# Optimization experiments

Measured on AMD Instinct MI355X. Metric: run time of the kernel, lower is better.

Reference implementation:

```python
import math
import jax
import jax.numpy as jnp
from jax import lax

D_MODEL = 2048
BATCH = 4
SEQ = 2048
DEPTH = 1
DEC_BATCH = 128
DEC_SEQ = 4
PAST_LEN = 2048
PAGE_SIZE = 128

N_HEADS = 16
N_KV_HEADS = 4
D_HEAD = 64
ATTN_W = N_HEADS * D_HEAD
KV_W = N_KV_HEADS * D_HEAD
IDX_HEADS = 8
D_IDX = 64
TOPK_MAX = 256
Q_BLOCK = 128
S5_W = D_MODEL // 2
S5_GROUP = 16
S5_GROUPS = S5_W // S5_GROUP
S5_STATE = 64
STEP_MIN = 0.001
STEP_MAX = 0.1
D_FF = 11 * D_MODEL // 4
CONV_W = 3
EPS = 1e-6
IN_SPLITS = (ATTN_W, KV_W, KV_W, IDX_HEADS * D_IDX, D_IDX, IDX_HEADS, S5_W, D_MODEL, D_MODEL)
IN_COLS = sum(IN_SPLITS)


def _rmsnorm(x, g):
    xf = x.astype(jnp.float32)
    y = xf * lax.rsqrt(jnp.mean(xf * xf, axis=-1, keepdims=True) + EPS) * g.astype(jnp.float32)
    return y.astype(x.dtype)


def _dsa_block(q, qi, wi, qpos, k, v, ki, kpos):
    b, t = q.shape[0], q.shape[1]
    k_sel = min(TOPK_MAX, k.shape[1] // 4)
    logits = jax.nn.relu(jnp.einsum('bthd,bsd->btsh', qi.astype(jnp.float32), ki.astype(jnp.float32)) * (D_IDX ** -0.5))
    score = jnp.einsum('btsh,bth->bts', logits, wi.astype(jnp.float32) * (IDX_HEADS ** -0.5))
    causal = kpos[None, :] <= qpos[:, None]
    score = jnp.where(causal[None], score, -jnp.inf)
    _, idx = lax.top_k(score, k_sel)
    valid = kpos[idx] <= qpos[None, :, None]
    gather = jax.vmap(lambda rows, ii: rows[ii])
    k_g = gather(k, idx).astype(jnp.float32)
    v_g = gather(v, idx).astype(jnp.float32)
    qg = q.reshape(b, t, N_KV_HEADS, N_HEADS // N_KV_HEADS, D_HEAD).astype(jnp.float32)
    s = jnp.einsum('btngd,btjnd->btngj', qg, k_g) * (D_HEAD ** -0.5)
    s = jnp.where(valid[:, :, None, None, :], s, -jnp.inf)
    p = jax.nn.softmax(s, axis=-1)
    o = jnp.einsum('btngj,btjnd->btngd', p, v_g)
    return o.reshape(b, t, ATTN_W).astype(q.dtype)


def _dsa_attend(q, qi, wi, qpos, k, v, ki, kpos):
    b, t = q.shape[0], q.shape[1]
    if t > Q_BLOCK and t % Q_BLOCK == 0:
        nb = t // Q_BLOCK

        def blocks(a):
            return jnp.moveaxis(a.reshape(b, nb, Q_BLOCK, *a.shape[2:]), 1, 0)

        out = lax.map(lambda args: _dsa_block(*args, k, v, ki, kpos),
                      (blocks(q), blocks(qi), blocks(wi), qpos.reshape(nb, Q_BLOCK)))
        return jnp.moveaxis(out, 0, 1).reshape(b, t, ATTN_W)
    return _dsa_block(q, qi, wi, qpos, k, v, ki, kpos)


def _lin_combine(left, right):
    a1, b1 = left
    a2, b2 = right
    return a2 * a1, a2 * b1 + b2


def _s5(u, x0_re, x0_im, a_re, a_im, log_step, b_re, b_im, c_re, c_im, d_skip):
    b, t = u.shape[0], u.shape[1]
    f32 = jnp.float32
    uf = u.astype(f32).reshape(b, t, S5_GROUPS, S5_GROUP)
    lam = lax.complex(a_re.astype(f32), a_im.astype(f32))
    step = jnp.exp(log_step.astype(f32))[:, None]
    lam_bar = jnp.exp(lam * step)
    b_bar = ((lam_bar - 1.0) / lam)[..., None] * lax.complex(b_re.astype(f32), b_im.astype(f32))
    bu = jnp.einsum('gpc,btgc->btgp', b_bar, uf.astype(jnp.complex64))
    x0 = lax.complex(x0_re.astype(f32), x0_im.astype(f32))
    bu = bu.at[:, 0].add(lam_bar[None] * x0)
    decay = jnp.broadcast_to(lam_bar, bu.shape)
    _, xs = lax.associative_scan(_lin_combine, (decay, bu), axis=1)
    c = lax.complex(c_re.astype(f32), c_im.astype(f32))
    y = jnp.real(jnp.einsum('gcp,btgp->btgc', c, xs)) + d_skip.astype(f32).reshape(S5_GROUPS, S5_GROUP) * uf
    last = xs[:, -1]
    return y.reshape(b, t, S5_W), jnp.real(last), jnp.imag(last)


def _conv_ffn(h, conv_state, w_up, conv_w, conv_b, w_down):
    t = h.shape[1]
    up = h @ w_up
    padded = jnp.concatenate([conv_state.astype(up.dtype), up], axis=1)
    mixed = conv_b
    for j in range(CONV_W):
        mixed = mixed + conv_w[j] * padded[:, j:j + t]
    gate, val = jnp.split(mixed, 2, axis=-1)
    out = (jax.nn.silu(gate) * val) @ w_down
    return out, padded[:, t:]


def _split_points():
    pts, acc = [], 0
    for w in IN_SPLITS[:-1]:
        acc += w
        pts.append(acc)
    return pts


def _layer(x, k_past, v_past, ki_past, s_re, s_im, conv_state, lp):
    (norm_mix, w_in, w_attn_proj, a_re, a_im, log_step, b_re, b_im, c_re, c_im, d_skip,
     w_glu, w_out, norm_ffn, w_up, conv_w, conv_b, w_down) = lp
    b, t = x.shape[0], x.shape[1]
    h = _rmsnorm(x, norm_mix)
    proj = h @ w_in
    q, k, v, qi, ki, wi, u, ga, gb = jnp.split(proj, _split_points(), axis=-1)
    q = q.reshape(b, t, N_HEADS, D_HEAD)
    k = k.reshape(b, t, N_KV_HEADS, D_HEAD)
    v = v.reshape(b, t, N_KV_HEADS, D_HEAD)
    qi = qi.reshape(b, t, IDX_HEADS, D_IDX)
    past = k_past.shape[1]
    k_all = jnp.concatenate([k_past.astype(k.dtype), k], axis=1)
    v_all = jnp.concatenate([v_past.astype(v.dtype), v], axis=1)
    ki_all = jnp.concatenate([ki_past.astype(ki.dtype), ki], axis=1)
    kpos = jnp.arange(past + t, dtype=jnp.int32)
    qpos = past + jnp.arange(t, dtype=jnp.int32)
    attn = _dsa_attend(q, qi, wi, qpos, k_all, v_all, ki_all, kpos)
    y_a = attn @ w_attn_proj
    s5_y, new_re, new_im = _s5(u, s_re, s_im, a_re, a_im, log_step, b_re, b_im, c_re, c_im, d_skip)
    z = jax.nn.gelu(s5_y).astype(x.dtype)
    glu_a, glu_g = jnp.split(z @ w_glu, 2, axis=-1)
    y_b = glu_a * jax.nn.sigmoid(glu_g)
    merged = jax.nn.sigmoid(ga) * y_a + jax.nn.sigmoid(gb) * y_b
    x = x + merged @ w_out
    ffn, new_conv = _conv_ffn(_rmsnorm(x, norm_ffn), conv_state, w_up, conv_w, conv_b, w_down)
    x = x + ffn
    return x, k, v, ki, new_re, new_im, new_conv


def setup_inputs(seed: int = 0) -> dict:
    key = jax.random.key(seed)
    ks = iter(jax.random.split(key, 40))
    f32 = jnp.float32

    def nrm(shape, scale):
        return jax.random.normal(next(ks), shape, f32) * scale

    n_pages = PAST_LEN // PAGE_SIZE
    n_pool = (DEC_BATCH * n_pages * 5) // 4
    page_table = jax.random.permutation(next(ks), n_pool)[:DEC_BATCH * n_pages].reshape(DEC_BATCH, n_pages).astype(jnp.int32)
    a_im_init = jnp.pi * jnp.arange(S5_STATE, dtype=f32)
    inp = {
        "x_prompt": nrm((BATCH, SEQ, D_MODEL), 1.0),
        "x_sample": nrm((DEC_BATCH, DEC_SEQ, D_MODEL), 1.0),
        "cache_k": nrm((DEPTH, n_pool, PAGE_SIZE, N_KV_HEADS, D_HEAD), 1.0),
        "cache_v": nrm((DEPTH, n_pool, PAGE_SIZE, N_KV_HEADS, D_HEAD), 1.0),
        "cache_kidx": nrm((DEPTH, n_pool, PAGE_SIZE, D_IDX), 1.0),
        "state_s5_re": nrm((DEPTH, DEC_BATCH, S5_GROUPS, S5_STATE), 0.3),
        "state_s5_im": nrm((DEPTH, DEC_BATCH, S5_GROUPS, S5_STATE), 0.3),
        "state_ffn_conv": nrm((DEPTH, DEC_BATCH, CONV_W - 1, 2 * D_FF), 1.0),
        "page_table": page_table,
        "norm_mix": 1.0 + nrm((DEPTH, D_MODEL), 0.02),
        "w_in": nrm((DEPTH, D_MODEL, IN_COLS), D_MODEL ** -0.5),
        "w_attn_proj": nrm((DEPTH, ATTN_W, D_MODEL), ATTN_W ** -0.5),
        "s5_a_re": -0.5 + nrm((DEPTH, S5_GROUPS, S5_STATE), 0.01),
        "s5_a_im": a_im_init + nrm((DEPTH, S5_GROUPS, S5_STATE), 0.01),
        "s5_log_step": jax.random.uniform(next(ks), (DEPTH, S5_GROUPS), f32, math.log(STEP_MIN), math.log(STEP_MAX)),
        "s5_b_re": nrm((DEPTH, S5_GROUPS, S5_STATE, S5_GROUP), (2 * S5_GROUP) ** -0.5),
        "s5_b_im": nrm((DEPTH, S5_GROUPS, S5_STATE, S5_GROUP), (2 * S5_GROUP) ** -0.5),
        "s5_c_re": nrm((DEPTH, S5_GROUPS, S5_GROUP, S5_STATE), (2 * S5_STATE) ** -0.5),
        "s5_c_im": nrm((DEPTH, S5_GROUPS, S5_GROUP, S5_STATE), (2 * S5_STATE) ** -0.5),
        "s5_d": nrm((DEPTH, S5_W), 1.0),
        "w_glu": nrm((DEPTH, S5_W, 2 * D_MODEL), S5_W ** -0.5),
        "w_out": nrm((DEPTH, D_MODEL, D_MODEL), D_MODEL ** -0.5),
        "norm_ffn": 1.0 + nrm((DEPTH, D_MODEL), 0.02),
        "w_up": nrm((DEPTH, D_MODEL, 2 * D_FF), D_MODEL ** -0.5),
        "conv_w": nrm((DEPTH, CONV_W, 2 * D_FF), CONV_W ** -0.5),
        "conv_b": nrm((DEPTH, 2 * D_FF), 0.02),
        "w_down": nrm((DEPTH, D_FF, D_MODEL), D_FF ** -0.5),
        "norm_final": 1.0 + nrm((D_MODEL,), 0.02),
    }
    return inp


def reference(x_prompt, x_sample, cache_k, cache_v, cache_kidx, state_s5_re, state_s5_im, state_ffn_conv,
              page_table, norm_mix, w_in, w_attn_proj, s5_a_re, s5_a_im, s5_log_step, s5_b_re, s5_b_im,
              s5_c_re, s5_c_im, s5_d, w_glu, w_out, norm_ffn, w_up, conv_w, conv_b, w_down, norm_final):
    xp, xs = x_prompt, x_sample
    bp, bs = xp.shape[0], xs.shape[0]
    kp_l, vp_l, kip_l, srp_l, sip_l, cp_l = [], [], [], [], [], []
    ks_l, vs_l, kis_l, srs_l, sis_l, cs_l = [], [], [], [], [], []
    for l in range(DEPTH):
        lp = (norm_mix[l], w_in[l], w_attn_proj[l], s5_a_re[l], s5_a_im[l], s5_log_step[l],
              s5_b_re[l], s5_b_im[l], s5_c_re[l], s5_c_im[l], s5_d[l], w_glu[l], w_out[l],
              norm_ffn[l], w_up[l], conv_w[l], conv_b[l], w_down[l])
        zk = jnp.zeros((bp, 0, N_KV_HEADS, D_HEAD), xp.dtype)
        zki = jnp.zeros((bp, 0, D_IDX), xp.dtype)
        zs = jnp.zeros((bp, S5_GROUPS, S5_STATE), jnp.float32)
        zc = jnp.zeros((bp, CONV_W - 1, 2 * D_FF), xp.dtype)
        xp, kp, vp, kip, srp, sip, cp = _layer(xp, zk, zk, zki, zs, zs, zc, lp)
        pk = cache_k[l][page_table].reshape(bs, -1, N_KV_HEADS, D_HEAD)
        pv = cache_v[l][page_table].reshape(bs, -1, N_KV_HEADS, D_HEAD)
        pki = cache_kidx[l][page_table].reshape(bs, -1, D_IDX)
        xs, ksm, vsm, kism, srs, sis, cs = _layer(xs, pk, pv, pki, state_s5_re[l], state_s5_im[l],
                                                 state_ffn_conv[l], lp)
        kp_l.append(kp); vp_l.append(vp); kip_l.append(kip); srp_l.append(srp); sip_l.append(sip); cp_l.append(cp)
        ks_l.append(ksm); vs_l.append(vsm); kis_l.append(kism); srs_l.append(srs); sis_l.append(sis); cs_l.append(cs)
    y_prompt = _rmsnorm(xp, norm_final)
    y_sample = _rmsnorm(xs, norm_final)
    return (y_prompt, y_sample,
            jnp.stack(kp_l), jnp.stack(vp_l), jnp.stack(kip_l), jnp.stack(srp_l), jnp.stack(sip_l), jnp.stack(cp_l),
            jnp.stack(ks_l), jnp.stack(vs_l), jnp.stack(kis_l), jnp.stack(srs_l), jnp.stack(sis_l), jnp.stack(cs_l))
```

## Files before the change

### kernel.hip

```cpp
#include <hip/hip_runtime.h>
#include <cstdio>
#include <cstdint>
namespace pg8 {
#define PG8_LAS __attribute__((address_space(3)))
typedef unsigned short bf16_t;
typedef short bf16x8 __attribute__((ext_vector_type(8)));
typedef float f32x4 __attribute__((ext_vector_type(4)));
typedef unsigned u32x4 __attribute__((ext_vector_type(4)));
typedef unsigned u32x2 __attribute__((ext_vector_type(2)));
constexpr int BM = 256, BK = 64, HALF = 128, HTB = HALF * BK * 2  , STAGE_BYTES = 8 * HTB, NXCD = 8, WGM = 8;
__host__ __device__ __forceinline__ int lds_byte(int r, int c) { const int st = (r >> 4) * 2 + (c >> 5), rr = r & 15, cc = c & 31, ob = rr * 64 + cc * 2; return st * 1024 + (ob ^ (((ob >> 9) & 1) << 5)); }
__host__ __device__ __forceinline__ void stage_rc(int b, int& R, int& C) { const int st = b / 1024, sb = b % 1024, swz = sb ^ (((sb >> 9) & 1) << 5); R = (st >> 1) * 16 + swz / 64; C = (st & 1) * 32 + (swz % 64) / 2; }
__host__ __device__ __forceinline__ int perm32(int rho) { const int n = rho >> 4, i = rho & 15; return 8 * (i >> 2) + 4 * n + (i & 3); }

struct Unit { int pm, pn, kofs; };
struct Gemm { const bf16_t* A; const bf16_t* Bt; int lda, ldb, K; };

struct StaticOrder {
    int nM, nN, nwg, G, c;
    __host__ __device__ void init(int M, int N, int G_, int c_) { nM = M / BM; nN = N / BM; nwg = nM * nN; G = G_; c = c_; }
    __host__ __device__ bool next(int i, Unit& u) const {
        const long L = (long)i * G + c; if (L >= nwg) return false;
        int wgid = (int)L; { const int q = nwg / NXCD, r = nwg % NXCD, xcd = wgid % NXCD, off = wgid / NXCD; wgid = (xcd < r ? xcd * (q + 1) : r * (q + 1) + (xcd - r) * q) + off; }
        const int nig = WGM * nN, gid = wgid / nig, fm = gid * WGM, gsz = (nM - fm) < WGM ? (nM - fm) : WGM;
// ... 437 lines not shown
        if ((++sp & 255u) == 0u) { if (xb_ld(&bar[XB_TMO])) break; if (sp > XB_SPIN_CAP) { atomicAdd(&bar[XB_TMO], 1u); break; } }
    }
    nloc = mine > 0u ? mine : 1u; nx = cnt > 0u ? cnt : 1u;
}
__device__ __forceinline__ void xcd_barrier(const XcdBarrier& b) {
    asm volatile("s_waitcnt vmcnt(0)" ::: "memory");
    __syncthreads();
    if (threadIdx.x == 0) {
        unsigned* bar = b.bar;
        __builtin_amdgcn_s_waitcnt(0);
        unsigned nloc = b.st[0], nx = b.st[1];
        if (nloc == 0u) { xcd_barrier_complete(bar, b.x, nloc, nx); b.st[0] = nloc; b.st[1] = nx; }
        const unsigned old = xb_add(&bar[XB_XSUB(b.x)], 1u);
        const unsigned gen = old / nloc;
        if (old + 1u == (gen + 1u) * nloc) {
            __builtin_amdgcn_fence(__ATOMIC_RELEASE, "agent");
            asm volatile("s_waitcnt vmcnt(0)" ::: "memory");
            const unsigned og = xb_add(&bar[XB_TOP], 1u);
            const unsigned tg = og / nx;
            if (og + 1u == (tg + 1u) * nx) xb_add(&bar[XB_TOPGEN], 1u);
            else XB_SPIN(xb_ld(&bar[XB_TOPGEN]) == tg, bar);
            __builtin_amdgcn_fence(__ATOMIC_ACQUIRE, "agent");
            xb_add(&bar[XB_XGEN(b.x)], 1u);
            asm volatile("s_waitcnt vmcnt(0)" ::: "memory");
        } else {
            XB_SPIN(xb_ld(&bar[XB_XGEN(b.x)]) == gen, bar);
            __builtin_amdgcn_fence(__ATOMIC_ACQUIRE, "agent");
            asm volatile("s_waitcnt vmcnt(0)" ::: "memory");
        }
    }
    __syncthreads();
}

struct Args { const void* in[28]; float* out; unsigned char* ws; int ph_lo, ph_hi, li, qoff; };
struct Frame {
    LAS unsigned char* lds;
    volatile LAS unsigned* MISC;
    gu32* ctl;
    int tid, lane, wave, vcu, G;
    const void* const* in; float* out; unsigned char* ws;
};
#define INF(k) ((const float*)F.in[k])
#define WSP(T, off) ((T*)(F.ws + (off)))
__device__ __forceinline__ float wave_sum(float v) {
#pragma unroll
    for (int o = 1; o < 64; o <<= 1) v += __shfl_xor(v, o);
    return v;
}
__device__ __forceinline__ int queue_pop(Frame& F, int q) {
    __syncthreads();
    if (F.tid == 0) F.MISC[16] = __hip_atomic_fetch_add(F.ctl + CW_QUEUE + 64 * q, 1u, RLX_AGENT);
    __syncthreads();
    return (int)F.MISC[16];
}

using pg8::Unit;
#define EPI_ARGS const f32x4 (&acc)[2][2][4][2], const Unit& u, int wr, int wc, int fr, int fq
__device__ __forceinline__ v4u pack8(f32x4 a, f32x4 b) { v4u w; w.x = pk2(a[0], a[1]); w.y = pk2(a[2], a[3]); w.z = pk2(b[0], b[1]); w.w = pk2(b[2], b[3]); return w; }
__device__ __forceinline__ void unpack8(v4u w, f32x4& a, f32x4& b) { a = (f32x4){bflo(w.x), bfhi(w.x), bflo(w.y), bfhi(w.y)}; b = (f32x4){bflo(w.z), bfhi(w.z), bflo(w.w), bfhi(w.w)}; }
__device__ __forceinline__ f32x4 sig4(f32x4 v) { return (f32x4){sigmoidf_(v[0]), sigmoidf_(v[1]), sigmoidf_(v[2]), sigmoidf_(v[3])}; }

struct EpiIn {
    static constexpr bool PERM = true, AFTER_DRAIN = false;
    bf16 *Q, *KB, *VB, *QI, *KI, *U, *SGA, *SGB; float* WI; const float* RS0; float* out;
    __device__ __forceinline__ void operator()(EPI_ARGS) const {
        const int row0 = u.pm * 256 + wr * 64 + fr, cl = wc * 32 + 8 * fq, pn = u.pn;
        if (pn < 4 || pn == 6 || pn == 7 || (pn >= 9 && pn < 13)) {
// ... 35 lines not shown
struct EpiGlu {
    static constexpr bool PERM = true, AFTER_DRAIN = false;
    const bf16* SGB; bf16* MRG;
    __device__ __forceinline__ void operator()(EPI_ARGS) const {
        const int row0 = u.pm * 256 + wr * 64 + fr, col = u.pn * 128 + wc * 32 + 8 * fq;
#pragma unroll
        for (int ai = 0; ai < 2; ++ai)
#pragma unroll
            for (int m = 0; m < 4; ++m) { const size_t off = (size_t)(row0 + ai * 128 + m * 16) * 2048 + col; f32x4 g0, g1; unpack8(*(const v4u*)(SGB + off), g0, g1);
                const f32x4 y0 = acc[ai][0][m][0] * sig4(acc[ai][1][m][0]) * g0, y1 = acc[ai][0][m][1] * sig4(acc[ai][1][m][1]) * g1;
                *(v4u*)(MRG + off) = pack8(y0, y1); }
    }
};
struct EpiProj {
    static constexpr bool PERM = true, AFTER_DRAIN = false;
    const bf16* SGA; bf16* MRG;
    __device__ __forceinline__ void operator()(EPI_ARGS) const {
        const int row0 = u.pm * 256 + wr * 64 + fr, col = u.pn * 256 + wc * 32 + 8 * fq;
#pragma unroll
        for (int ai = 0; ai < 2; ++ai)
#pragma unroll
            for (int m = 0; m < 4; ++m)
#pragma unroll
                for (int bj = 0; bj < 2; ++bj) { const size_t off = (size_t)(row0 + ai * 128 + m * 16) * 2048 + col + bj * 128; f32x4 g0, g1, p0, p1; unpack8(*(const v4u*)(SGA + off), g0, g1); unpack8(*(const v4u*)(MRG + off), p0, p1);
                    *(v4u*)(MRG + off) = pack8(p0 + g0 * acc[ai][bj][m][0], p1 + g1 * acc[ai][bj][m][1]); }
    }
};
struct EpiOut {
    static constexpr bool PERM = true, AFTER_DRAIN = false;
    const float *xP, *xS; float* out; bf16* X1B; float* SS1;
    __device__ __forceinline__ void operator()(EPI_ARGS) const {
        const int row0 = u.pm * 256 + wr * 64 + fr, col = u.pn * 256 + wc * 32 + 8 * fq;
#pragma unroll
        for (int ai = 0; ai < 2; ++ai)
#pragma unroll
            for (int m = 0; m < 4; ++m) { const int r = row0 + ai * 128 + m * 16; const float* xrow = (r < MP ? xP + (size_t)r * 2048 : xS + (size_t)(r - MP) * 2048) + col; float* yrow = out + (size_t)r * 2048 + col;
                float ss = 0.f;
#pragma unroll
                for (int bj = 0; bj < 2; ++bj) { const f32x4 v0 = *(const f32x4*)(xrow + bj * 128) + acc[ai][bj][m][0], v1 = *(const f32x4*)(xrow + bj * 128 + 4) + acc[ai][bj][m][1];
                    *(f32x4*)(yrow + bj * 128) = v0; *(f32x4*)(yrow + bj * 128 + 4) = v1; *(v4u*)(X1B + (size_t)r * 2048 + col + bj * 128) = pack8(v0, v1);
                    ss += (v0[0] * v0[0] + v0[1] * v0[1]) + (v0[2] * v0[2] + v0[3] * v0[3]) + (v1[0] * v1[0] + v1[1] * v1[1]) + (v1[2] * v1[2] + v1[3] * v1[3]); }
                ss += __shfl_xor(ss, 16); ss += __shfl_xor(ss, 32);
                if (fq == 0) SS1[(size_t)r * 32 + u.pn * 4 + wc] = ss; }
    }
};
__device__ __forceinline__ float row_rs(const float* part) {
    const f32x4* p = (const f32x4*)part; float s = 0.f;
#pragma unroll
    for (int i = 0; i < 8; ++i) { const f32x4 v = p[i]; s += (v[0] + v[1]) + (v[2] + v[3]); }
    return 1.0f / sqrtf(s * (1.0f / 2048.0f) + EPS_);
}
struct EpiUp {
    static constexpr bool PERM = true, AFTER_DRAIN = false;
    const float* SS1; bf16* UP; float* out;
    __device__ __forceinline__ void operator()(EPI_ARGS) const {
        const int row0 = u.pm * 256 + wr * 64 + fr, cl = wc * 32 + 8 * fq;
#pragma unroll
        for (int ai = 0; ai < 2; ++ai)
#pragma unroll
            for (int m = 0; m < 4; ++m) { const int r = row0 + ai * 128 + m * 16; const float s = row_rs(SS1 + (size_t)r * 32); bf16* rowp = UP + (size_t)r * DFF2 + u.pn * 256 + cl;
                float* cdst = nullptr;
                if (r < MP) { const int t = r & 2047; if (t >= 2046) cdst = out + O_CP + (size_t)((r >> 11) * 2 + (t - 2046)) * DFF2; }
                else { const int t = (r - MP) & 3; if (t >= 2) cdst = out + O_CS + (size_t)(((r - MP) >> 2) * 2 + (t - 2)) * DFF2; }
#pragma unroll
                for (int bj = 0; bj < 2; ++bj) { const f32x4 v0 = acc[ai][bj][m][0] * s, v1 = acc[ai][bj][m][1] * s; *(v4u*)(rowp + bj * 128) = pack8(v0, v1);
                    if (cdst) { float* d = cdst + (bj ? DFF : 0) + u.pn * 128 + cl; *(f32x4*)d = v0; *(f32x4*)(d + 4) = v1; } } }
    }
};
struct EpiDown {
    static constexpr bool PERM = true, AFTER_DRAIN = false;
    float* out; float* SS2;
    __device__ __forceinline__ void operator()(EPI_ARGS) const {
        const int row0 = u.pm * 256 + wr * 64 + fr, col = u.pn * 256 + wc * 32 + 8 * fq;
#pragma unroll
        for (int ai = 0; ai < 2; ++ai)
#pragma unroll
            for (int m = 0; m < 4; ++m) { const int r = row0 + ai * 128 + m * 16; float* yrow = out + (size_t)r * 2048 + col; float ss = 0.f;
#pragma unroll
                for (int bj = 0; bj < 2; ++bj) { const f32x4 v0 = *(const f32x4*)(yrow + bj * 128) + acc[ai][bj][m][0], v1 = *(const f32x4*)(yrow + bj * 128 + 4) + acc[ai][bj][m][1];
                    *(f32x4*)(yrow + bj * 128) = v0; *(f32x4*)(yrow + bj * 128 + 4) = v1;
                    ss += (v0[0] * v0[0] + v0[1] * v0[1]) + (v0[2] * v0[2] + v0[3] * v0[3]) + (v1[0] * v1[0] + v1[1] * v1[1]) + (v1[2] * v1[2] + v1[3] * v1[3]); }
                ss += __shfl_xor(ss, 16); ss += __shfl_xor(ss, 32);
                if (fq == 0) SS2[(size_t)r * 32 + u.pn * 4 + wc] = ss; }
    }
};
struct OrderGlu {
    int c;
    __device__ __forceinline__ bool next(int i, Unit& u) const {
        if (i < 2) { const int x = c & 7, ii = c >> 3; u.pm = 4 * x + (ii >> 3); u.pn = 2 * (ii & 7) + i; u.kofs = 0; return true; }
        if (i < 4 && c < 16) { u.pm = 32 + (c >> 3); u.pn = 2 * (c & 7) + (i - 2); u.kofs = 0; return true; }
        return false; }
    __device__ __forceinline__ void a_ready(const Unit&) const {}
    __device__ __forceinline__ void done(const Unit&) const {}
};
struct OrderProj {
    int c;
    __device__ __forceinline__ bool next(int i, Unit& u) const {
        if (i == 0) { const int x = c & 7, ii = c >> 3; u.pm = 4 * x + (ii >> 3); u.pn = ii & 7; u.kofs = 0; return true; }
        if (i == 1 && c < 16) { u.pm = 32 + (c >> 3); u.pn = c & 7; u.kofs = 0; return true; }
        return false; }
    __device__ __forceinline__ void a_ready(const Unit&) const {}
    __device__ __forceinline__ void done(const Unit&) const {}
};

template <int MAT> __device__ __forceinline__ int colmap(int n) {
    if (MAT == 0) return n < 2120 ? n : (n < 2304 ? -1 : n - 184);
    if (MAT == 2) { const int j = n >> 8, i = n & 255; return i < 128 ? 128 * j + i : 2048 + 128 * j + (i - 128); }
    if (MAT == 4) { const int j = n >> 8, i = n & 255; return i < 128 ? 128 * j + i : DFF + 128 * j + (i - 128); }
    return n;
}
template <int MAT> __device__ __forceinline__ void p0_transpose_item(const float* W, int K, int Nsrc, int Nrows, const float* gain, bf16* WT, LAS float* scr, int item, int lane) {
    const int nblk = Nrows / 64, kb = item / nblk, nb = item % nblk, k0 = 64 * kb, n0 = 64 * nb;
    const int c4 = lane & 15, kr = lane >> 4;
    const int nc = colmap<MAT>(n0 + 4 * c4);
    f32x4 v[16];
#pragma unroll
    for (int i = 0; i < 16; ++i) { const int kk = 4 * i + kr; v[i] = (f32x4){0.f, 0.f, 0.f, 0.f}; if (nc >= 0) v[i] = *(const f32x4*)(W + (size_t)(k0 + kk) * Nsrc + nc); }
#pragma unroll
    for (int i = 0; i < 16; ++i) { const int kk = 4 * i + kr; f32x4 t = v[i]; if (gain) t = t * gain[k0 + kk];
        scr[kk * 65 + 4 * c4 + 0] = t[0]; scr[kk * 65 + 4 * c4 + 1] = t[1]; scr[kk * 65 + 4 * c4 + 2] = t[2]; scr[kk * 65 + 4 * c4 + 3] = t[3]; }
    LDS_WAIT(); asm volatile("" ::: "memory");
    const int c = lane & 7;
#pragma unroll
    for (int j = 0; j < 8; ++j) { const int n = (lane >> 3) + 8 * j; const LAS float* s = scr + (8 * c) * 65 + n;
        v4u o; o.x = pk2(s[0 * 65], s[1 * 65]); o.y = pk2(s[2 * 65], s[3 * 65]); o.z = pk2(s[4 * 65], s[5 * 65]); o.w = pk2(s[6 * 65], s[7 * 65]);
        *(GAS v4u*)(WT + (size_t)(n0 + n) * K + k0 + 8 * c) = o; }
    LDS_WAIT(); asm volatile("" ::: "memory");
}
__device__ __forceinline__ void p0_prologue(Frame& F) {
    LAS float* scr = (LAS float*)(F.lds + RING_OFF + F.wave * 17408);
    const int gw = F.vcu * 8 + F.wave, NGW = F.G * 8;
    constexpr int I0 = 32 * (NIN / 64), I1 = 16 * 32, I2 = 16 * 64, I3 = 32 * 32, I4 = 32 * (DFF2 / 64), I5 = 88 * 32;
// ... 413 lines not shown
        for (int j = 0; j < 3; ++j)
#pragma unroll
            for (int e = 0; e < 8; ++e) { wg[j][e] = cw[(size_t)j * DFF2 + c + e]; wv[j][e] = cw[(size_t)j * DFF2 + DFF + c + e]; }
#pragma unroll
        for (int e = 0; e < 8; ++e) { bg[e] = cb[c + e]; bv[e] = cb[DFF + c + e]; }
        f32x4 g2[2], g1[2], v2[2], v1[2];
        const int r0 = rb * 32;
#define loadrow(r_, g_, v_) do { const v4u a_ = *(const v4u*)(UP + (size_t)(r_) * DFF2 + ucol), bb_ = *(const v4u*)(UP + (size_t)(r_) * DFF2 + ucol + 128); unpack8(a_, g_[0], g_[1]); unpack8(bb_, v_[0], v_[1]); } while (0)
        if (r0 < MP && (r0 & 2047) != 0) { loadrow(r0 - 2, g2, v2); loadrow(r0 - 1, g1, v1); }
        else { g2[0] = g2[1] = g1[0] = g1[1] = v2[0] = v2[1] = v1[0] = v1[1] = (f32x4){0.f, 0.f, 0.f, 0.f}; }
        for (int rr = 0; rr < 32; ++rr) {
            const int r = r0 + rr;
            if (r >= MP && ((r - MP) & 3) == 0) {
                const float* s0 = cst + (size_t)((r - MP) >> 2) * 2 * DFF2; const float* s1 = s0 + DFF2;
                g2[0] = *(const f32x4*)(s0 + c); g2[1] = *(const f32x4*)(s0 + c + 4); v2[0] = *(const f32x4*)(s0 + DFF + c); v2[1] = *(const f32x4*)(s0 + DFF + c + 4);
                g1[0] = *(const f32x4*)(s1 + c); g1[1] = *(const f32x4*)(s1 + c + 4); v1[0] = *(const f32x4*)(s1 + DFF + c); v1[1] = *(const f32x4*)(s1 + DFF + c + 4);
            }
            f32x4 g0[2], v0[2]; loadrow(r, g0, v0);
            float o[8];
#pragma unroll
            for (int e = 0; e < 8; ++e) { const int hh = e >> 2, ee = e & 3;
                const float gm = bg[e] + wg[0][e] * g2[hh][ee] + wg[1][e] * g1[hh][ee] + wg[2][e] * g0[hh][ee];
                const float vm = bv[e] + wv[0][e] * v2[hh][ee] + wv[1][e] * v1[hh][ee] + wv[2][e] * v0[hh][ee];
                o[e] = gm * sigmoidf_(gm) * vm; }
            v4u ow; ow.x = pk2(o[0], o[1]); ow.y = pk2(o[2], o[3]); ow.z = pk2(o[4], o[5]); ow.w = pk2(o[6], o[7]);
            *(v4u*)(ACT + (size_t)r * DFF + c) = ow;
            g2[0] = g1[0]; g2[1] = g1[1]; v2[0] = v1[0]; v2[1] = v1[1]; g1[0] = g0[0]; g1[1] = g0[1]; v1[0] = v0[0]; v1[1] = v0[1];
        }
    }
}
#undef loadrow
__device__ __forceinline__ void p9_final(Frame& F) {
    const int gw = F.vcu * 8 + F.wave, NGW = F.G * 8;
    const float* gf = INF(27); const float* SS2 = WSP(float, WS_SS2);
    for (int m = gw; m < MROWS; m += NGW) {
        const float rs = row_rs(SS2 + (size_t)m * 32);
        GAS f32x4* yr = (GAS f32x4*)(F.out + (size_t)m * 2048) + F.lane; const f32x4* gr = (const f32x4*)gf + F.lane;
#pragma unroll
        for (int j = 0; j < 8; ++j) { const f32x4 v = yr[64 * j]; yr[64 * j] = v * rs * gr[64 * j]; }
    }
}

constexpr int NPHASE = 10;
__global__ void __launch_bounds__(512, 2) hybrid_fwd(Args args) {
    extern __shared__ __attribute__((aligned(16))) unsigned char lds[];
    Frame F;
    F.lds = (LAS unsigned char*)lds;
    F.MISC = (volatile LAS unsigned*)(F.lds + MISC_OFF);
    F.tid = threadIdx.x; F.lane = F.tid & 63; F.wave = __builtin_amdgcn_readfirstlane(F.tid >> 6);
    F.G = gridDim.x; { const int bx = blockIdx.x; F.vcu = (F.G % 8 == 0) ? (bx % 8) * (F.G / 8) + bx / 8 : bx; }
    F.in = args.in; F.out = args.out; F.ws = args.ws; F.ctl = (gu32*)(args.ws + WS_CTL);
    for (int u = F.tid; u < 128; u += 512) ((LAS unsigned*)(F.lds + MISC_OFF))[u] = 0u;
    __syncthreads();
    const int lo = args.ph_lo, hi = args.ph_hi;
    const bool multi = (hi - lo) > 1;
    XcdBarrier bar; bar.bar = (unsigned*)(F.ctl + CW_BAR) + args.li * XCD_BAR_WORDS; bar.x = 0; bar.st = nullptr;
    if (multi) bar = xcd_barrier_post((unsigned*)(F.ctl + CW_BAR) + args.li * XCD_BAR_WORDS, F.MISC + 8);
#ifndef PH_MASK
#define PH_MASK 0x3ff
#endif
#define IN(k) (((PH_MASK >> (k)) & 1) && lo <= (k) && (k) < hi)
#define SEAM(k) do { if (IN(k) && IN((k) + 1)) xcd_barrier(bar); } while (0)
    const int c = (int)blockIdx.x;

    if (IN(0)) { p0_prologue(F); SEAM(0); }

    if (IN(1)) {
        pg8::Gemm g{WSP(bf16, WS_XB), WSP(bf16, WS_WIN), 2048, 2048, 2048}; pg8::StaticOrder S; S.init(MROWS, NIN, F.G, c);
        EpiIn E{WSP(bf16, WS_Q), WSP(bf16, WS_KB), WSP(bf16, WS_VB), WSP(bf16, WS_QI), WSP(bf16, WS_KI), WSP(bf16, WS_U), WSP(bf16, WS_SGA), WSP(bf16, WS_SGB), WSP(float, WS_WI), WSP(float, WS_RS0), F.out};
        pg8::gemm_phase<EpiIn, pg8::StaticOrder, true, true>(F.lds + RING_OFF, g, S, E);
        SEAM(1);
    }

    if (IN(2)) {
#ifndef P2_MASK
#define P2_MASK 7
#endif
        const int qb0 = args.qoff;
        if (P2_MASK & 1) for (;;) { const int u = queue_pop(F, qb0 + 0); if (u >= 128) break; s5_unit(F, u & 1, u >> 1); }
        if (P2_MASK & 2) for (;;) { const int u = queue_pop(F, qb0 + 1); if (u >= 256) break; idx_unit_prompt(F, u & 3, 63 - (u >> 2)); }
        if (P2_MASK & 4) for (;;) { const int u = queue_pop(F, qb0 + 2); if (u >= 128) break; idx_unit_sample(F, u); }
        SEAM(2);
    }

    if (IN(3)) {
        {
        const attn_body::bf16* Qp = (const attn_body::bf16*)WSP(bf16, WS_Q);
        const int bh = F.vcu >> 2, s = F.vcu & 3;
#ifndef P3_MASK
#define P3_MASK 3
#endif
        if (F.G == 256 && (P3_MASK & 1)) {
            if (c & 1) { sattn_unit(F, c >> 2, c & 3); }
            for (int i = 0; i < 2; ++i)
                attn_body::attn_unit<8>(bh >> 4, bh & 15, i == 0 ? 7 - s : s, Qp, (const attn_body::bf16*)WSP(bf16, WS_KB), (const attn_body::bf16*)WSP(bf16, WS_VB), (attn_body::bf16*)WSP(bf16, WS_O),
                                        WSP(unsigned, WS_MASK), (char*)lds + RING_OFF, (char*)lds + AMASK_OFF);
        }
        if (P3_MASK & 2) for (int v = c; v < 512; v += F.G) { if (F.G == 256 && (c & 1) && v == c) continue; sattn_unit(F, v >> 2, v & 3); }
        }
        SEAM(3);
    }

    if (IN(4)) {
        { pg8::Gemm g{WSP(bf16, WS_Z), WSP(bf16, WS_WG), 1024, 1024, 1024}; OrderGlu S{c}; EpiGlu E{WSP(bf16, WS_SGB), WSP(bf16, WS_MRG)};
          pg8::gemm_phase<EpiGlu, OrderGlu, true, true>(F.lds + RING_OFF, g, S, E); }
        { pg8::Gemm g{WSP(bf16, WS_O), WSP(bf16, WS_WP), 1024, 1024, 1024}; OrderProj S{c}; EpiProj E{WSP(bf16, WS_SGA), WSP(bf16, WS_MRG)};
          pg8::gemm_phase<EpiProj, OrderProj, true, true>(F.lds + RING_OFF, g, S, E); }
        SEAM(4);
    }

    if (IN(5)) {
        pg8::Gemm g{WSP(bf16, WS_MRG), WSP(bf16, WS_WO), 2048, 2048, 2048}; pg8::StaticOrder S; S.init(MROWS, 2048, F.G, c);
        EpiOut E{INF(0), INF(1), F.out, WSP(bf16, WS_XB), WSP(float, WS_SS1)};
        pg8::gemm_phase<EpiOut, pg8::StaticOrder, true, true>(F.lds + RING_OFF, g, S, E);
        SEAM(5);
    }

    if (IN(6)) {
        pg8::Gemm g{WSP(bf16, WS_XB), WSP(bf16, WS_WUP), 2048, 2048, 2048}; pg8::StaticOrder S; S.init(MROWS, DFF2, F.G, c);
        EpiUp E{WSP(float, WS_SS1), WSP(bf16, WS_UP), F.out};
        pg8::gemm_phase<EpiUp, pg8::StaticOrder, true, true>(F.lds + RING_OFF, g, S, E);
        SEAM(6);
    }

    if (IN(7)) { p7_convgate(F); SEAM(7); }

    if (IN(8)) {
        pg8::Gemm g{WSP(bf16, WS_ACT), WSP(bf16, WS_WDN), DFF, DFF, DFF}; pg8::StaticOrder S; S.init(MROWS, 2048, F.G, c);
        EpiDown E{F.out, WSP(float, WS_SS2)};
        pg8::gemm_phase<EpiDown, pg8::StaticOrder, true, true>(F.lds + RING_OFF, g, S, E);
        SEAM(8);
    }

    if (IN(9)) { p9_final(F); }
#undef IN
#undef SEAM
}

#ifndef MK_N_LAUNCHES
#define MK_N_LAUNCHES 1
#endif
extern "C" void kernel_launch(void* const* d_in, const int* in_sizes, int n_in, void* d_out, int out_size, void* d_ws, size_t ws_size, hipStream_t stream) {
    static int grid = 0;
    if (grid == 0) {
        if (n_in != 28 || (size_t)out_size != O_END || ws_size < WS_END) { fprintf(stderr, "kernel_launch: unexpected shapes: n_in %d out %d ws %zu (want 28, %zu, >= %zu)\n", n_in, out_size, ws_size, (size_t)O_END, (size_t)WS_END); grid = -1; return; }
        int dev = 0, cus = 0, per_cu = 0;
        if (hipGetDevice(&dev) != hipSuccess || hipDeviceGetAttribute(&cus, hipDeviceAttributeMultiprocessorCount, dev) != hipSuccess) { grid = -1; return; }
        if (hipFuncSetAttribute((const void*)hybrid_fwd, hipFuncAttributeMaxDynamicSharedMemorySize, LDS_BYTES) != hipSuccess) { fprintf(stderr, "kernel_launch: hipFuncSetAttribute failed\n"); grid = -1; return; }
        if (hipOccupancyMaxActiveBlocksPerMultiprocessor(&per_cu, (const void*)hybrid_fwd, 512, LDS_BYTES) != hipSuccess || per_cu < 1) fprintf(stderr, "kernel_launch: occupancy query reports %d\n", per_cu);
        (void)hipGetLastError();
        grid = cus;
        if (grid != 256) fprintf(stderr, "kernel_launch: %d CUs (built for 256)\n", grid);
    }
    if (grid < 0) return;
    (void)hipMemsetAsync((char*)d_ws + WS_CTL, 0, CTL_ZERO_BYTES, stream);
    Args a{};
    for (int i = 0; i < 28; ++i) a.in[i] = d_in[i];
    a.out = (float*)d_out; a.ws = (unsigned char*)d_ws;
#ifdef PROBE_PHASE
    { const int k = PROBE_PHASE; const int cuts[4] = {0, k + 1, k + 1, NPHASE}; const int los[3] = {0, k, k + 1};
      for (int li = 0; li < 3; ++li) { a.ph_lo = los[li]; a.ph_hi = (li == 1) ? k + 1 : cuts[li == 0 ? 1 : 3]; a.li = li; a.qoff = (li == 1) ? 3 : 0; if (a.ph_lo < a.ph_hi) hipLaunchKernelGGL(hybrid_fwd, dim3(grid), dim3(512), LDS_BYTES, stream, a); } }
#else
    if (MK_N_LAUNCHES == 1) { a.ph_lo = 0; a.ph_hi = NPHASE; hipLaunchKernelGGL(hybrid_fwd, dim3(grid), dim3(512), LDS_BYTES, stream, a); }
    else for (int p = 0; p < NPHASE; ++p) { a.ph_lo = p; a.ph_hi = p + 1; hipLaunchKernelGGL(hybrid_fwd, dim3(grid), dim3(512), LDS_BYTES, stream, a); }
#endif
}
```

Before: 1.651 ms.

## Split sample rows out of big GEMMs into small per-CU 64x64 MFMA tiles

The 512 sample-group rows (MP onward) are taken out of the 256x256-tiled GEMM phases 4, 5 and 8 and handled by a new small-tile routine. It splits a 64x64 output over 8 waves along K and reduces the partial sums through LDS, so all 256 CUs share the sample work instead of a few large tiles. The final-norm sum of squares is now computed in p9 rather than accumulated in the down-projection epilogue. The epilogues also preload residual reads before their stores, and EpiUp computes the row scales once and shuffles them across lanes. The cost is extra LDS reduction traffic and a K split of 22 chunks in p8_sample with small per-wave work. Probe flags are added to skip either path.

```diff
diff --git a/kernel.hip b/kernel.hip
--- a/kernel.hip
+++ b/kernel.hip
@@ -493,7 +493,7 @@
     __syncthreads();
 }
 
-struct Args { const void* in[28]; float* out; unsigned char* ws; int ph_lo, ph_hi, li, qoff; };
+struct Args { const void* in[28]; float* out; unsigned char* ws; int ph_lo, ph_hi, li, qoff, flags, pad; };
 struct Frame {
     LAS unsigned char* lds;
     volatile LAS unsigned* MISC;
@@ -595,16 +595,22 @@
     __device__ __forceinline__ void operator()(EPI_ARGS) const {
         const int row0 = u.pm * 256 + wr * 64 + fr, col = u.pn * 256 + wc * 32 + 8 * fq;
 #pragma unroll
-        for (int ai = 0; ai < 2; ++ai)
-#pragma unroll
-            for (int m = 0; m < 4; ++m) { const int r = row0 + ai * 128 + m * 16; const float* xrow = (r < MP ? xP + (size_t)r * 2048 : xS + (size_t)(r - MP) * 2048) + col; float* yrow = out + (size_t)r * 2048 + col;
+        for (int ai = 0; ai < 2; ++ai) {
+            f32x4 xv[4][2][2];
+#pragma unroll
+            for (int m = 0; m < 4; ++m) { const int r = row0 + ai * 128 + m * 16; const float* xrow = (r < MP ? xP + (size_t)r * 2048 : xS + (size_t)(r - MP) * 2048) + col;
+#pragma unroll
+                for (int bj = 0; bj < 2; ++bj) { xv[m][bj][0] = *(const f32x4*)(xrow + bj * 128); xv[m][bj][1] = *(const f32x4*)(xrow + bj * 128 + 4); } }
+#pragma unroll
+            for (int m = 0; m < 4; ++m) { const int r = row0 + ai * 128 + m * 16; float* yrow = out + (size_t)r * 2048 + col;
                 float ss = 0.f;
 #pragma unroll
-                for (int bj = 0; bj < 2; ++bj) { const f32x4 v0 = *(const f32x4*)(xrow + bj * 128) + acc[ai][bj][m][0], v1 = *(const f32x4*)(xrow + bj * 128 + 4) + acc[ai][bj][m][1];
+                for (int bj = 0; bj < 2; ++bj) { const f32x4 v0 = xv[m][bj][0] + acc[ai][bj][m][0], v1 = xv[m][bj][1] + acc[ai][bj][m][1];
                     *(f32x4*)(yrow + bj * 128) = v0; *(f32x4*)(yrow + bj * 128 + 4) = v1; *(v4u*)(X1B + (size_t)r * 2048 + col + bj * 128) = pack8(v0, v1);
                     ss += (v0[0] * v0[0] + v0[1] * v0[1]) + (v0[2] * v0[2] + v0[3] * v0[3]) + (v1[0] * v1[0] + v1[1] * v1[1]) + (v1[2] * v1[2] + v1[3] * v1[3]); }
                 ss += __shfl_xor(ss, 16); ss += __shfl_xor(ss, 32);
                 if (fq == 0) SS1[(size_t)r * 32 + u.pn * 4 + wc] = ss; }
+        }
     }
 };
 __device__ __forceinline__ float row_rs(const float* part) {
@@ -617,11 +623,15 @@
     static constexpr bool PERM = true, AFTER_DRAIN = false;
     const float* SS1; bf16* UP; float* out;
     __device__ __forceinline__ void operator()(EPI_ARGS) const {
-        const int row0 = u.pm * 256 + wr * 64 + fr, cl = wc * 32 + 8 * fq;
+        const int row0 = u.pm * 256 + wr * 64 + fr, cl = wc * 32 + 8 * fq, lane = fr + 16 * fq;
+        const float rsA = row_rs(SS1 + (size_t)(u.pm * 256 + wr * 64 + lane) * 32), rsB = row_rs(SS1 + (size_t)(u.pm * 256 + 128 + wr * 64 + lane) * 32);
+        float rs[2][4];
+#pragma unroll
+        for (int m = 0; m < 4; ++m) { rs[0][m] = __shfl(rsA, 16 * m + fr); rs[1][m] = __shfl(rsB, 16 * m + fr); }
 #pragma unroll
         for (int ai = 0; ai < 2; ++ai)
 #pragma unroll
-            for (int m = 0; m < 4; ++m) { const int r = row0 + ai * 128 + m * 16; const float s = row_rs(SS1 + (size_t)r * 32); bf16* rowp = UP + (size_t)r * DFF2 + u.pn * 256 + cl;
+            for (int m = 0; m < 4; ++m) { const int r = row0 + ai * 128 + m * 16; const float s = rs[ai][m]; bf16* rowp = UP + (size_t)r * DFF2 + u.pn * 256 + cl;
                 float* cdst = nullptr;
                 if (r < MP) { const int t = r & 2047; if (t >= 2046) cdst = out + O_CP + (size_t)((r >> 11) * 2 + (t - 2046)) * DFF2; }
                 else { const int t = (r - MP) & 3; if (t >= 2) cdst = out + O_CS + (size_t)(((r - MP) >> 2) * 2 + (t - 2)) * DFF2; }
@@ -632,26 +642,27 @@
 };
 struct EpiDown {
     static constexpr bool PERM = true, AFTER_DRAIN = false;
-    float* out; float* SS2;
+    float* out;
     __device__ __forceinline__ void operator()(EPI_ARGS) const {
         const int row0 = u.pm * 256 + wr * 64 + fr, col = u.pn * 256 + wc * 32 + 8 * fq;
 #pragma unroll
-        for (int ai = 0; ai < 2; ++ai)
-#pragma unroll
-            for (int m = 0; m < 4; ++m) { const int r = row0 + ai * 128 + m * 16; float* yrow = out + (size_t)r * 2048 + col; float ss = 0.f;
-#pragma unroll
-                for (int bj = 0; bj < 2; ++bj) { const f32x4 v0 = *(const f32x4*)(yrow + bj * 128) + acc[ai][bj][m][0], v1 = *(const f32x4*)(yrow + bj * 128 + 4) + acc[ai][bj][m][1];
-                    *(f32x4*)(yrow + bj * 128) = v0; *(f32x4*)(yrow + bj * 128 + 4) = v1;
-                    ss += (v0[0] * v0[0] + v0[1] * v0[1]) + (v0[2] * v0[2] + v0[3] * v0[3]) + (v1[0] * v1[0] + v1[1] * v1[1]) + (v1[2] * v1[2] + v1[3] * v1[3]); }
-                ss += __shfl_xor(ss, 16); ss += __shfl_xor(ss, 32);
-                if (fq == 0) SS2[(size_t)r * 32 + u.pn * 4 + wc] = ss; }
+        for (int ai = 0; ai < 2; ++ai) {
+            f32x4 yv[4][2][2];
+#pragma unroll
+            for (int m = 0; m < 4; ++m) { const float* yrow = out + (size_t)(row0 + ai * 128 + m * 16) * 2048 + col;
+#pragma unroll
+                for (int bj = 0; bj < 2; ++bj) { yv[m][bj][0] = *(const f32x4*)(yrow + bj * 128); yv[m][bj][1] = *(const f32x4*)(yrow + bj * 128 + 4); } }
+#pragma unroll
+            for (int m = 0; m < 4; ++m) { float* yrow = out + (size_t)(row0 + ai * 128 + m * 16) * 2048 + col;
+#pragma unroll
+                for (int bj = 0; bj < 2; ++bj) { *(f32x4*)(yrow + bj * 128) = yv[m][bj][0] + acc[ai][bj][m][0]; *(f32x4*)(yrow + bj * 128 + 4) = yv[m][bj][1] + acc[ai][bj][m][1]; } }
+        }
     }
 };
 struct OrderGlu {
     int c;
     __device__ __forceinline__ bool next(int i, Unit& u) const {
         if (i < 2) { const int x = c & 7, ii = c >> 3; u.pm = 4 * x + (ii >> 3); u.pn = 2 * (ii & 7) + i; u.kofs = 0; return true; }
-        if (i < 4 && c < 16) { u.pm = 32 + (c >> 3); u.pn = 2 * (c & 7) + (i - 2); u.kofs = 0; return true; }
         return false; }
     __device__ __forceinline__ void a_ready(const Unit&) const {}
     __device__ __forceinline__ void done(const Unit&) const {}
@@ -660,7 +671,6 @@
     int c;
     __device__ __forceinline__ bool next(int i, Unit& u) const {
         if (i == 0) { const int x = c & 7, ii = c >> 3; u.pm = 4 * x + (ii >> 3); u.pn = ii & 7; u.kofs = 0; return true; }
-        if (i == 1 && c < 16) { u.pm = 32 + (c >> 3); u.pn = c & 7; u.kofs = 0; return true; }
         return false; }
     __device__ __forceinline__ void a_ready(const Unit&) const {}
     __device__ __forceinline__ void done(const Unit&) const {}
@@ -1140,13 +1150,108 @@
 #undef loadrow
 __device__ __forceinline__ void p9_final(Frame& F) {
     const int gw = F.vcu * 8 + F.wave, NGW = F.G * 8;
-    const float* gf = INF(27); const float* SS2 = WSP(float, WS_SS2);
+    const float* gf = INF(27);
     for (int m = gw; m < MROWS; m += NGW) {
-        const float rs = row_rs(SS2 + (size_t)m * 32);
         GAS f32x4* yr = (GAS f32x4*)(F.out + (size_t)m * 2048) + F.lane; const f32x4* gr = (const f32x4*)gf + F.lane;
-#pragma unroll
-        for (int j = 0; j < 8; ++j) { const f32x4 v = yr[64 * j]; yr[64 * j] = v * rs * gr[64 * j]; }
-    }
+        f32x4 v[8]; float s = 0.f;
+#pragma unroll
+        for (int j = 0; j < 8; ++j) { v[j] = yr[64 * j]; s += (v[j][0] * v[j][0] + v[j][1] * v[j][1]) + (v[j][2] * v[j][2] + v[j][3] * v[j][3]); }
+        const float rs = 1.0f / sqrtf(wave_sum(s) * (1.0f / 2048.0f) + EPS_);
+#pragma unroll
+        for (int j = 0; j < 8; ++j) yr[64 * j] = v[j] * rs * gr[64 * j];
+    }
+}
+
+#define MFMA16(a, b, c) __builtin_amdgcn_mfma_f32_16x16x32_bf16((a), (b), (c), 0, 0, 0)
+constexpr int SG_PITCH = 68;
+template <int KW, int NSTG = 4> __device__ __forceinline__ void sg64(LAS float* red, const bf16* A, int lda, const bf16* B, int ldb, int wave, int lane, float (&out)[8]) {
+    constexpr int NST = KW < NSTG ? KW : NSTG;
+    const int fr = lane & 15, fq = lane >> 4;
+    const bf16* ap = A + (size_t)fr * lda + wave * (KW * 32) + 8 * fq;
+    const bf16* bp = B + (size_t)fr * ldb + wave * (KW * 32) + 8 * fq;
+    f32x4 acc[4][4];
+#pragma unroll
+    for (int i = 0; i < 4; ++i)
+#pragma unroll
+        for (int j = 0; j < 4; ++j) acc[i][j] = (f32x4){0.f, 0.f, 0.f, 0.f};
+    bf16x8 fa[NST][4], fb[NST][4];
+#pragma unroll
+    for (int st = 0; st < NST; ++st)
+#pragma unroll
+        for (int i = 0; i < 4; ++i) { fa[st][i] = *(const bf16x8*)(ap + (size_t)(16 * i) * lda + st * 32); fb[st][i] = *(const bf16x8*)(bp + (size_t)(16 * i) * ldb + st * 32); }
+#pragma unroll
+    for (int ks = 0; ks < KW; ++ks) {
+        const int st = ks % NST;
+#pragma unroll
+        for (int i = 0; i < 4; ++i)
+#pragma unroll
+            for (int j = 0; j < 4; ++j) acc[i][j] = MFMA16(fb[st][j], fa[st][i], acc[i][j]);
+        if (ks + NST < KW) {
+#pragma unroll
+            for (int i = 0; i < 4; ++i) { fa[st][i] = *(const bf16x8*)(ap + (size_t)(16 * i) * lda + (ks + NST) * 32); fb[st][i] = *(const bf16x8*)(bp + (size_t)(16 * i) * ldb + (ks + NST) * 32); }
+        }
+        __builtin_amdgcn_sched_barrier(0);
+    }
+#pragma unroll
+    for (int i = 0; i < 4; ++i)
+#pragma unroll
+        for (int j = 0; j < 4; ++j) *(LAS f32x4*)(red + (size_t)(wave * 64 + 16 * i + fr) * SG_PITCH + 16 * j + 4 * fq) = acc[i][j];
+    LDS_WAIT(); __syncthreads();
+    const int row = 8 * wave + (lane >> 3), c0 = 8 * (lane & 7);
+    f32x4 s0 = {0.f, 0.f, 0.f, 0.f}, s1 = {0.f, 0.f, 0.f, 0.f};
+#pragma unroll
+    for (int w = 0; w < 8; ++w) { s0 += *(const LAS f32x4*)(red + (size_t)(w * 64 + row) * SG_PITCH + c0); s1 += *(const LAS f32x4*)(red + (size_t)(w * 64 + row) * SG_PITCH + c0 + 4); }
+    out[0] = s0[0]; out[1] = s0[1]; out[2] = s0[2]; out[3] = s0[3]; out[4] = s1[0]; out[5] = s1[1]; out[6] = s1[2]; out[7] = s1[3];
+    LDS_WAIT(); __syncthreads();
+}
+__device__ __forceinline__ void p4_sample(Frame& F, int c) {
+    LAS float* red = (LAS float*)F.lds;
+    const int m0 = MP + 64 * (c >> 5), n0 = 64 * (c & 31);
+    const bf16* WG = WSP(bf16, WS_WG) + (size_t)(256 * (n0 >> 7) + (n0 & 127)) * 1024;
+    const int r = m0 + 8 * F.wave + (F.lane >> 3), col = n0 + 8 * (F.lane & 7); const size_t off = (size_t)r * 2048 + col;
+    float t[8];
+#pragma unroll
+    for (int e = 0; e < 8; ++e) t[e] = 0.f;
+#pragma unroll 1
+    for (int q = 0; q < 3; ++q) {
+        const bf16* Ap = (q == 2 ? WSP(bf16, WS_O) : WSP(bf16, WS_Z)) + (size_t)m0 * 1024;
+        const bf16* Bp = q == 0 ? WG + (size_t)128 * 1024 : (q == 1 ? WG : WSP(bf16, WS_WP) + (size_t)n0 * 1024);
+        float v[8];
+        sg64<4, 2>(red, Ap, 1024, Bp, 1024, F.wave, F.lane, v);
+        if (q == 0) {
+#pragma unroll
+            for (int e = 0; e < 8; ++e) t[e] = sigmoidf_(v[e]);
+        } else {
+            f32x4 s0, s1; unpack8(*(const v4u*)((q == 1 ? WSP(bf16, WS_SGB) : WSP(bf16, WS_SGA)) + off), s0, s1);
+#pragma unroll
+            for (int e = 0; e < 8; ++e) { const float sc = e < 4 ? s0[e & 3] : s1[e & 3]; t[e] = (q == 1) ? t[e] * v[e] * sc : t[e] + v[e] * sc; }
+        }
+    }
+    v4u w; w.x = pk2(t[0], t[1]); w.y = pk2(t[2], t[3]); w.z = pk2(t[4], t[5]); w.w = pk2(t[6], t[7]);
+    *(v4u*)(WSP(bf16, WS_MRG) + off) = w;
+}
+__device__ __forceinline__ void p5_sample(Frame& F, int c) {
+    LAS float* red = (LAS float*)F.lds;
+    const int m0 = MP + 64 * (c >> 5), n0 = 64 * (c & 31);
+    float a[8];
+    sg64<8>(red, WSP(bf16, WS_MRG) + (size_t)m0 * 2048, 2048, WSP(bf16, WS_WO) + (size_t)n0 * 2048, 2048, F.wave, F.lane, a);
+    const int r = m0 + 8 * F.wave + (F.lane >> 3), col = n0 + 8 * (F.lane & 7);
+    const float* xr = INF(1) + (size_t)(r - MP) * 2048 + col; float* yr = F.out + (size_t)r * 2048 + col;
+    const f32x4 x0 = *(const f32x4*)xr, x1 = *(const f32x4*)(xr + 4);
+    const f32x4 v0 = x0 + (f32x4){a[0], a[1], a[2], a[3]}, v1 = x1 + (f32x4){a[4], a[5], a[6], a[7]};
+    *(f32x4*)yr = v0; *(f32x4*)(yr + 4) = v1; *(v4u*)(WSP(bf16, WS_XB) + (size_t)r * 2048 + col) = pack8(v0, v1);
+    float ss = (v0[0] * v0[0] + v0[1] * v0[1]) + (v0[2] * v0[2] + v0[3] * v0[3]) + (v1[0] * v1[0] + v1[1] * v1[1]) + (v1[2] * v1[2] + v1[3] * v1[3]);
+    ss = dpp_sum8(ss);
+    if ((F.lane & 7) == 0) WSP(float, WS_SS1)[(size_t)r * 32 + (c & 31)] = ss;
+}
+__device__ __forceinline__ void p8_sample(Frame& F, int c) {
+    LAS float* red = (LAS float*)F.lds;
+    const int m0 = MP + 64 * (c >> 5), n0 = 64 * (c & 31);
+    float a[8];
+    sg64<22>(red, WSP(bf16, WS_ACT) + (size_t)m0 * DFF, DFF, WSP(bf16, WS_WDN) + (size_t)n0 * DFF, DFF, F.wave, F.lane, a);
+    const int r = m0 + 8 * F.wave + (F.lane >> 3), col = n0 + 8 * (F.lane & 7);
+    float* yr = F.out + (size_t)r * 2048 + col;
+    *(f32x4*)yr = *(const f32x4*)yr + (f32x4){a[0], a[1], a[2], a[3]}; *(f32x4*)(yr + 4) = *(const f32x4*)(yr + 4) + (f32x4){a[4], a[5], a[6], a[7]};
 }
 
 constexpr int NPHASE = 10;
@@ -1210,17 +1315,21 @@
     }
 
     if (IN(4)) {
+        if (!(args.flags & 1)) {
         { pg8::Gemm g{WSP(bf16, WS_Z), WSP(bf16, WS_WG), 1024, 1024, 1024}; OrderGlu S{c}; EpiGlu E{WSP(bf16, WS_SGB), WSP(bf16, WS_MRG)};
           pg8::gemm_phase<EpiGlu, OrderGlu, true, true>(F.lds + RING_OFF, g, S, E); }
         { pg8::Gemm g{WSP(bf16, WS_O), WSP(bf16, WS_WP), 1024, 1024, 1024}; OrderProj S{c}; EpiProj E{WSP(bf16, WS_SGA), WSP(bf16, WS_MRG)};
           pg8::gemm_phase<EpiProj, OrderProj, true, true>(F.lds + RING_OFF, g, S, E); }
+        }
+        if (!(args.flags & 2)) p4_sample(F, c);
         SEAM(4);
     }
 
     if (IN(5)) {
-        pg8::Gemm g{WSP(bf16, WS_MRG), WSP(bf16, WS_WO), 2048, 2048, 2048}; pg8::StaticOrder S; S.init(MROWS, 2048, F.G, c);
+        pg8::Gemm g{WSP(bf16, WS_MRG), WSP(bf16, WS_WO), 2048, 2048, 2048}; pg8::StaticOrder S; S.init(MP, 2048, F.G, c);
         EpiOut E{INF(0), INF(1), F.out, WSP(bf16, WS_XB), WSP(float, WS_SS1)};
-        pg8::gemm_phase<EpiOut, pg8::StaticOrder, true, true>(F.lds + RING_OFF, g, S, E);
+        if (!(args.flags & 1)) pg8::gemm_phase<EpiOut, pg8::StaticOrder, true, true>(F.lds + RING_OFF, g, S, E);
+        if (!(args.flags & 2)) p5_sample(F, c);
         SEAM(5);
     }
 
@@ -1234,9 +1343,10 @@
     if (IN(7)) { p7_convgate(F); SEAM(7); }
 
     if (IN(8)) {
-        pg8::Gemm g{WSP(bf16, WS_ACT), WSP(bf16, WS_WDN), DFF, DFF, DFF}; pg8::StaticOrder S; S.init(MROWS, 2048, F.G, c);
-        EpiDown E{F.out, WSP(float, WS_SS2)};
-        pg8::gemm_phase<EpiDown, pg8::StaticOrder, true, true>(F.lds + RING_OFF, g, S, E);
+        pg8::Gemm g{WSP(bf16, WS_ACT), WSP(bf16, WS_WDN), DFF, DFF, DFF}; pg8::StaticOrder S; S.init(MP, 2048, F.G, c);
+        EpiDown E{F.out};
+        if (!(args.flags & 1)) pg8::gemm_phase<EpiDown, pg8::StaticOrder, true, true>(F.lds + RING_OFF, g, S, E);
+        if (!(args.flags & 2)) p8_sample(F, c);
         SEAM(8);
     }
 
@@ -1265,9 +1375,12 @@
     Args a{};
     for (int i = 0; i < 28; ++i) a.in[i] = d_in[i];
     a.out = (float*)d_out; a.ws = (unsigned char*)d_ws;
+#ifndef PROBE_FLAGS
+#define PROBE_FLAGS 0
+#endif
 #ifdef PROBE_PHASE
     { const int k = PROBE_PHASE; const int cuts[4] = {0, k + 1, k + 1, NPHASE}; const int los[3] = {0, k, k + 1};
-      for (int li = 0; li < 3; ++li) { a.ph_lo = los[li]; a.ph_hi = (li == 1) ? k + 1 : cuts[li == 0 ? 1 : 3]; a.li = li; a.qoff = (li == 1) ? 3 : 0; if (a.ph_lo < a.ph_hi) hipLaunchKernelGGL(hybrid_fwd, dim3(grid), dim3(512), LDS_BYTES, stream, a); } }
+      for (int li = 0; li < 3; ++li) { a.ph_lo = los[li]; a.ph_hi = (li == 1) ? k + 1 : cuts[li == 0 ? 1 : 3]; a.li = li; a.qoff = (li == 1) ? 3 : 0; a.flags = (li == 1) ? PROBE_FLAGS : 0; if (a.ph_lo < a.ph_hi) hipLaunchKernelGGL(hybrid_fwd, dim3(grid), dim3(512), LDS_BYTES, stream, a); } }
 #else
     if (MK_N_LAUNCHES == 1) { a.ph_lo = 0; a.ph_hi = NPHASE; hipLaunchKernelGGL(hybrid_fwd, dim3(grid), dim3(512), LDS_BYTES, stream, a); }
     else for (int p = 0; p < NPHASE; ++p) { a.ph_lo = p; a.ph_hi = p + 1; hipLaunchKernelGGL(hybrid_fwd, dim3(grid), dim3(512), LDS_BYTES, stream, a); }
```

Result: faster. 1.487 ms (-10.0%).
